# Optimization experiments

Hardware: AMD Instinct MI355X
Metric: run time of the kernel (lower is better)

The kernel has to match this reference:

```python
import math
import jax, jax.numpy as jnp
from jax import lax

D_MODEL = 1024
BATCH = 2
SEQ = 16384
DEPTH = 4
DEC_BATCH = 32
DEC_SEQ = 32
PAST_LEN = 1024

CHUNK = 64
N_META = 16
N_A_LAYERS = DEPTH // 2
N_B_LAYERS = DEPTH - N_A_LAYERS
SSM_GROUP = 16
N_GROUPS = D_MODEL // SSM_GROUP
SSM_STATE = 64
HEAD_DIM = 64
N_HEADS = D_MODEL // HEAD_DIM
N_KV_HEADS = 4
Q_PER_KV = N_HEADS // N_KV_HEADS
WINDOW = 128
LEFT_CHUNKS = WINDOW // CHUNK
BAND = WINDOW + CHUNK
N_BUCKETS = 32
MAX_DISTANCE = 128
D_FF = ((8 * D_MODEL // 3 + 255) // 256) * 256
EPS = 1e-6
NEG = -1e30


F32 = jnp.float32


def rmsnorm(x, g):
    xf = x.astype(F32)
    y = xf * lax.rsqrt(jnp.mean(xf * xf, axis=-1, keepdims=True) + EPS)
    return (y * g.astype(F32)).astype(x.dtype)


def swiglu(x, w_in, w_out):
    gate, up = jnp.split(x @ w_in, 2, axis=-1)
    return (jax.nn.silu(gate) * up) @ w_out


def s5_discretize(a_re, a_im, log_dt, b_re, b_im):
    a_re = a_re.astype(F32)
    a_im = a_im.astype(F32)
    dt = jnp.exp(log_dt.astype(F32))[:, None]
    mag = jnp.exp(a_re * dt)
    ang = a_im * dt
    abar_re = mag * jnp.cos(ang)
    abar_im = mag * jnp.sin(ang)
    num_re = abar_re - 1.0
    num_im = abar_im
    inv = 1.0 / (a_re * a_re + a_im * a_im)
    f_re = (num_re * a_re + num_im * a_im) * inv
    f_im = (num_im * a_re - num_re * a_im) * inv
    b_re = b_re.astype(F32)
    b_im = b_im.astype(F32)
    bbar_re = f_re[..., None] * b_re - f_im[..., None] * b_im
    bbar_im = f_re[..., None] * b_im + f_im[..., None] * b_re
    return abar_re, abar_im, bbar_re, bbar_im


def _linrec_combine(e1, e2):
    a1r, a1i, b1r, b1i = e1
    a2r, a2i, b2r, b2i = e2
    return (a2r * a1r - a2i * a1i, a2r * a1i + a2i * a1r,
            a2r * b1r - a2i * b1i + b2r, a2r * b1i + a2i * b1r + b2i)


def s5_block(u, h_re, h_im, disc, c_re, c_im, d_skip):
    abar_re, abar_im, bbar_re, bbar_im = disc
    bu_re = jnp.einsum('blgc,gpc->blgp', u, bbar_re)
    bu_im = jnp.einsum('blgc,gpc->blgp', u, bbar_im)
    first_re = abar_re * h_re - abar_im * h_im + bu_re[:, 0]
    first_im = abar_re * h_im + abar_im * h_re + bu_im[:, 0]
    bu_re = bu_re.at[:, 0].set(first_re)
    bu_im = bu_im.at[:, 0].set(first_im)
    a_re = jnp.broadcast_to(abar_re, bu_re.shape)
    a_im = jnp.broadcast_to(abar_im, bu_im.shape)
    _, _, hs_re, hs_im = lax.associative_scan(_linrec_combine, (a_re, a_im, bu_re, bu_im), axis=1)
    y = (jnp.einsum('blgp,gcp->blgc', hs_re, c_re)
         - jnp.einsum('blgp,gcp->blgc', hs_im, c_im) + d_skip * u)
    return y, hs_re[:, -1], hs_im[:, -1]


def s5_scan(u, h_re, h_im, disc, c_re, c_im, d_skip, block):
    bsz, length = u.shape[:2]
    nb = length // block
    ub = jnp.swapaxes(u.reshape(bsz, nb, block, N_GROUPS, SSM_GROUP), 0, 1)

    def step(carry, u_blk):
        y, hr, hi = s5_block(u_blk, carry[0], carry[1], disc, c_re, c_im, d_skip)
        return (hr, hi), y

    (h_re, h_im), ys = lax.scan(step, (h_re, h_im), ub)
    return jnp.swapaxes(ys, 0, 1).reshape(bsz, length, D_MODEL), h_re, h_im


def a_layer(x, h_re, h_im, l, block, ssm, norm_mix, norm_ffn, w_ffn_in, w_ffn_out):
    a_re, a_im, log_dt, b_re, b_im, c_re, c_im, d_skip, w_glu = ssm
    disc = s5_discretize(a_re[l], a_im[l], log_dt[l], b_re[l], b_im[l])
    bsz, length, _ = x.shape
    u = rmsnorm(x, norm_mix[l]).astype(F32).reshape(bsz, length, N_GROUPS, SSM_GROUP)
    y, h_re, h_im = s5_scan(u, h_re.astype(F32), h_im.astype(F32), disc,
                            c_re[l].astype(F32), c_im[l].astype(F32), d_skip[l].astype(F32), block)
    val, gate = jnp.split(jax.nn.gelu(y).astype(x.dtype) @ w_glu[l], 2, axis=-1)
    x = x + val * jax.nn.sigmoid(gate)
    x = x + swiglu(rmsnorm(x, norm_ffn[l]), w_ffn_in[l], w_ffn_out[l])
    return x, h_re, h_im


def shared_kv(x, norm_kv, w_kv, k_norm):
    k, v = jnp.split(rmsnorm(x, norm_kv) @ w_kv, 2, axis=-1)
    k = k.reshape(*x.shape[:-1], N_KV_HEADS, HEAD_DIM)
    v = v.reshape(*x.shape[:-1], N_KV_HEADS, HEAD_DIM)
    return rmsnorm(k, k_norm), v


def rel_bucket(rel):
    half = N_BUCKETS // 2
    max_exact = half // 2
    n = jnp.abs(rel)
    nf = jnp.maximum(n, 1).astype(F32)
    large = max_exact + (jnp.log(nf / max_exact) / math.log(MAX_DISTANCE / max_exact)
                         * (half - max_exact)).astype(jnp.int32)
    large = jnp.minimum(large, half - 1)
    return jnp.where(rel > 0, half, 0) + jnp.where(n < max_exact, n, large)


def rel_bias_lookup(rel, rel_bias):
    b = rel_bias.astype(F32)[rel_bucket(rel)]
    b = b.reshape(*rel.shape, N_KV_HEADS, Q_PER_KV)
    return jnp.moveaxis(b, 1, -1)


def queries(xn, w_q_l, q_norm_l):
    q = (xn @ w_q_l).reshape(*xn.shape[:-1], N_KV_HEADS, Q_PER_KV, HEAD_DIM)
    return rmsnorm(q, q_norm_l).astype(F32) * (HEAD_DIM ** -0.5)


def sink_attention(q, k_meta, v_meta, k, v, bias_meta, bias_band, band_mask, sinks):
    lm = jnp.einsum('...qkgd,mkd->...qkgm', q, k_meta.astype(F32)) + bias_meta
    lb = jnp.einsum('...qkgd,...skd->...qkgs', q, k.astype(F32)) + bias_band
    lb = jnp.where(band_mask, lb, NEG)
    s = sinks.astype(F32).reshape(N_KV_HEADS, Q_PER_KV, 1)
    m = jnp.maximum(jnp.maximum(lm.max(-1, keepdims=True), lb.max(-1, keepdims=True)), s)
    pm = jnp.exp(lm - m)
    pb = jnp.exp(lb - m)
    den = pm.sum(-1, keepdims=True) + pb.sum(-1, keepdims=True) + jnp.exp(s - m)
    out = (jnp.einsum('...qkgm,mkd->...qkgd', pm, v_meta.astype(F32))
           + jnp.einsum('...qkgs,...skd->...qkgd', pb, v.astype(F32)))
    return out / den


def window_attention_prompt(xn, w_q_l, q_norm_l, sinks_l, w_o_l, k_fr, v_fr, k_meta, v_meta, rel_bias):
    bsz, seq, _ = xn.shape
    nc = seq // CHUNK
    q = queries(xn, w_q_l, q_norm_l).reshape(bsz, nc, CHUNK, N_KV_HEADS, Q_PER_KV, HEAD_DIM)
    pad = ((0, 0), (WINDOW, 0), (0, 0), (0, 0))
    kp = jnp.pad(k_fr, pad).reshape(bsz, nc + LEFT_CHUNKS, CHUNK, N_KV_HEADS, HEAD_DIM)
    vp = jnp.pad(v_fr, pad).reshape(bsz, nc + LEFT_CHUNKS, CHUNK, N_KV_HEADS, HEAD_DIM)
    k_band = jnp.concatenate([kp[:, i:i + nc] for i in range(LEFT_CHUNKS + 1)], axis=2)
    v_band = jnp.concatenate([vp[:, i:i + nc] for i in range(LEFT_CHUNKS + 1)], axis=2)
    qi = jnp.arange(CHUNK)
    sj = jnp.arange(BAND)
    bias_band = rel_bias_lookup(sj[None, :] - WINDOW - qi[:, None], rel_bias)
    t = jnp.arange(seq)
    mj = jnp.arange(N_META)
    bias_meta = rel_bias_lookup(mj[None, :] - N_META - t[:, None], rel_bias).reshape(
        nc, CHUNK, N_KV_HEADS, Q_PER_KV, N_META)
    key_chunk = jnp.arange(nc)[:, None] - LEFT_CHUNKS + sj[None, :] // CHUNK
    mask = (key_chunk >= 0)[:, None, None, None, :]
    out = sink_attention(q, k_meta, v_meta, k_band, v_band, bias_meta, bias_band, mask, sinks_l)
    return out.reshape(bsz, seq, N_HEADS * HEAD_DIM).astype(xn.dtype) @ w_o_l


def window_attention_sample(xn, w_q_l, q_norm_l, sinks_l, w_o_l, cache_k, cache_v, k_new, v_new,
                            k_meta, v_meta, rel_bias):
    bsz, ds, _ = xn.shape
    q = queries(xn, w_q_l, q_norm_l)
    k = jnp.concatenate([cache_k.astype(k_new.dtype), k_new], axis=1)
    v = jnp.concatenate([cache_v.astype(v_new.dtype), v_new], axis=1)
    qi = jnp.arange(ds)
    sj = jnp.arange(WINDOW + ds)
    bias_band = rel_bias_lookup(sj[None, :] - WINDOW - qi[:, None], rel_bias)
    t = PAST_LEN + qi
    mj = jnp.arange(N_META)
    bias_meta = rel_bias_lookup(mj[None, :] - N_META - t[:, None], rel_bias)
    out = sink_attention(q, k_meta, v_meta, k, v, bias_meta, bias_band, jnp.asarray(True), sinks_l)
    return out.reshape(bsz, ds, N_HEADS * HEAD_DIM).astype(xn.dtype) @ w_o_l


def setup_inputs(seed: int = 0) -> dict:
    key = jax.random.key(seed)
    k = jax.random.split(key, 28)

    def nrm(kk, shape, scale):
        return jax.random.normal(kk, shape, F32) * scale

    def gain(kk, shape):
        return 1.0 + 0.02 * jax.random.normal(kk, shape, F32)

    na, nb, g, p, c = N_A_LAYERS, N_B_LAYERS, N_GROUPS, SSM_STATE, SSM_GROUP
    hd_all = N_HEADS * HEAD_DIM
    kv_all = N_KV_HEADS * HEAD_DIM
    n_idx = jnp.arange(p, dtype=F32)
    return {
        "x_prompt": nrm(k[0], (BATCH, SEQ, D_MODEL), 1.0),
        "x_sample": nrm(k[1], (DEC_BATCH, DEC_SEQ, D_MODEL), 1.0),
        "state_ssm_re": nrm(k[2], (na, DEC_BATCH, g, p), 0.1),
        "state_ssm_im": nrm(k[3], (na, DEC_BATCH, g, p), 0.1),
        "cache_k": nrm(k[4], (DEC_BATCH, WINDOW, N_KV_HEADS, HEAD_DIM), 1.0),
        "cache_v": nrm(k[5], (DEC_BATCH, WINDOW, N_KV_HEADS, HEAD_DIM), 1.0),
        "meta_tokens": nrm(k[6], (N_META, D_MODEL), 1.0),
        "norm_mix": gain(k[7], (DEPTH, D_MODEL)),
        "norm_ffn": gain(k[8], (DEPTH, D_MODEL)),
        "ssm_a_re": -0.5 + nrm(k[9], (na, g, p), 0.01),
        "ssm_a_im": math.pi * n_idx + nrm(k[10], (na, g, p), 0.01),
        "ssm_log_dt": jax.random.uniform(k[11], (na, g), F32, math.log(1e-3), math.log(1e-1)),
        "ssm_b_re": nrm(k[12], (na, g, p, c), (2 * c) ** -0.5),
        "ssm_b_im": nrm(k[13], (na, g, p, c), (2 * c) ** -0.5),
        "ssm_c_re": nrm(k[14], (na, g, c, p), 2.0 * p ** -0.5),
        "ssm_c_im": nrm(k[15], (na, g, c, p), 2.0 * p ** -0.5),
        "ssm_d": nrm(k[16], (na, g, c), 0.5),
        "w_glu": nrm(k[17], (na, D_MODEL, 2 * D_MODEL), D_MODEL ** -0.5),
        "w_ffn_in": nrm(k[18], (DEPTH, D_MODEL, 2 * D_FF), D_MODEL ** -0.5),
        "w_ffn_out": nrm(k[19], (DEPTH, D_FF, D_MODEL), D_FF ** -0.5),
        "norm_kv": gain(k[20], (D_MODEL,)),
        "w_kv": nrm(k[21], (D_MODEL, 2 * kv_all), D_MODEL ** -0.5),
# ... rest of the reference not shown
```

## Files before the change

kernel.hip:

```cpp
#include <hip/hip_runtime.h>
#include <hip/hip_cooperative_groups.h>
#include <cstdio>
#include <cstdint>
namespace cg = cooperative_groups;

typedef unsigned short bf16_t;
typedef short bf16x8 __attribute__((ext_vector_type(8)));
typedef float f32x4 __attribute__((ext_vector_type(4)));
typedef float f32x16 __attribute__((ext_vector_type(16)));
typedef unsigned u32x4 __attribute__((ext_vector_type(4)));
typedef unsigned u32x2 __attribute__((ext_vector_type(2)));

constexpr int D = 1024, SEQ = 16384, NB = 2, DB = 32, DS = 32, FF = 2816;
constexpr int R_PROMPT = 0, R_SAMPLE = 32768, R_META = 33792, R_REAL = 33808, R_PAD = 34048;
constexpr int NTM = R_PAD / 256;
constexpr int NCH = 2 * 1025 + 64, NCH_PAD = 2304;
constexpr int KROWS = 32768 + 32 * 160 + 16;
constexpr int KS_BASE = 32768, KM_BASE = 32768 + 5120;
constexpr size_t VT_S = (size_t)2 * 4 * 64 * 16384, VT_M = VT_S + (size_t)32 * 4 * 64 * 160;

constexpr size_t O_YP = 0, O_YS = 33554432, O_PRE = O_YS + 1048576, O_PIM = O_PRE + 16384, O_PK = O_PIM + 16384, O_PV = O_PK + 65536,
                 O_SRE = O_PV + 65536, O_SIM = O_SRE + 262144, O_SK = O_SIM + 262144, O_SV = O_SK + 262144, O_END = O_SV + 262144;

constexpr size_t al(size_t x) { return (x + 255) & ~(size_t)255; }
constexpr size_t W_XMETA = 0;
constexpr size_t W_XB = al(W_XMETA + (size_t)256 * D * 4);
constexpr size_t W_RS = al(W_XB + (size_t)R_PAD * D * 2);
constexpr size_t W_UB = al(W_RS + (size_t)R_PAD * 4);
constexpr size_t W_YG = al(W_UB + (size_t)R_PAD * D * 2);
constexpr size_t W_SB = al(W_YG + (size_t)R_PAD * D * 2);
constexpr size_t W_HIN = al(W_SB + (size_t)NCH_PAD * 8192 * 4);
constexpr size_t W_KB = al(W_HIN + (size_t)NCH_PAD * 8192 * 2);
constexpr size_t W_VT = al(W_KB + (size_t)(KROWS + 16) * 256 * 2);
constexpr size_t W_WGLU = al(W_VT + (size_t)(KROWS + 16) * 256 * 2);
constexpr size_t W_WIN = al(W_WGLU + (size_t)2 * 2048 * 1024 * 2);
constexpr size_t W_WOUT = al(W_WIN + (size_t)4 * 5632 * 1024 * 2);
constexpr size_t W_WQKV = al(W_WOUT + (size_t)4 * 1024 * FF * 2);
constexpr size_t W_WO = al(W_WQKV + (size_t)2560 * 1024 * 2);
constexpr size_t W_BS1 = al(W_WO + (size_t)2 * 1024 * 1024 * 2);
constexpr size_t W_BS3 = al(W_BS1 + (size_t)2 * 8192 * 512 * 2);
constexpr size_t W_A16 = al(W_BS3 + (size_t)2 * 16384 * 384 * 2);
constexpr size_t W_BAR = al(W_A16 + (size_t)2 * 64 * 64 * 8);
constexpr size_t W_END = al(W_BAR + (size_t)4096 * 4);
constexpr size_t W_HB = W_UB;
constexpr size_t W_KVRAW = W_SB;
constexpr size_t W_PART = W_UB + (size_t)R_PAD * FF * 2;
constexpr int SPLIT_ROW0 = 32768, SPLIT_ROWS = R_PAD - 32768, SPLIT_PM0 = 128;
static_assert(W_PART + (size_t)11 * SPLIT_ROWS * D * 4 <= W_KB, "partials overlay");
static_assert((size_t)R_PAD * FF * 2 <= W_HIN - W_UB, "hb overlay");
static_assert((size_t)R_PAD * 512 * 4 <= W_HIN - W_SB, "kvraw overlay");
static_assert(W_END <= (size_t)512 * 1024 * 1024, "workspace");

constexpr int LDS_BYTES = 147456;
constexpr int XB_LDS_OFF = LDS_BYTES - 16;
constexpr int PROBE = 0;

struct Params {
  const float* in[28];
  float* out;
  unsigned char* ws;
};

extern __shared__ __attribute__((aligned(16))) unsigned char shm[];

__device__ __forceinline__ unsigned cvt_pk_bf16(float lo, float hi) { unsigned r; asm volatile("v_cvt_pk_bf16_f32 %0, %1, %2" : "=v"(r) : "v"(lo), "v"(hi)); return r; }
__device__ __forceinline__ bf16_t f2bf(float f) { return (bf16_t)(cvt_pk_bf16(f, 0.f) & 0xffffu); }
__device__ __forceinline__ float bf2f(unsigned b) { return __uint_as_float(b << 16); }
__device__ __forceinline__ f32x4 unpack4(u32x2 r) { return (f32x4){__uint_as_float(r.x << 16), __uint_as_float(r.x & 0xffff0000u), __uint_as_float(r.y << 16), __uint_as_float(r.y & 0xffff0000u)}; }
__device__ __forceinline__ float shx(float v, int o, int lane) { return __int_as_float(__builtin_amdgcn_ds_bpermute((lane ^ o) << 2, __float_as_int(v))); }
__device__ __forceinline__ float wave_sum(float v, int lane) {
#pragma unroll
  for (int o = 1; o < 64; o <<= 1) v += shx(v, o, lane);
  return v;
}
__device__ __forceinline__ int tid_o() { int t = threadIdx.x; asm volatile("" : "+v"(t)); return t; }
__device__ __forceinline__ int bid_o() { int b = blockIdx.x; asm volatile("" : "+s"(b)); return b; }
__device__ __forceinline__ int gdim_o() { int b = gridDim.x; asm volatile("" : "+s"(b)); return b; }
__device__ __forceinline__ float sigmoidf_(float x) { return __builtin_amdgcn_rcpf(1.f + __expf(-x)); }
__device__ __forceinline__ float gelu_tanh(float x) {
  const float x2 = x * x;
  const float w = x * (-2.302208198f - 0.102943242f * x2);
  return x * __builtin_amdgcn_rcpf(1.f + __builtin_amdgcn_exp2f(w));
}
__device__ __forceinline__ float* xrow_ptr(const Params& p, int row) {
  return row < R_META ? p.out + (size_t)row * D : (float*)(p.ws + W_XMETA) + (size_t)(row - R_META) * D;
}
__device__ __forceinline__ const float* xsrc_ptr(const Params& p, int row) {
  return row < R_SAMPLE ? p.in[0] + (size_t)row * D : row < R_META ? p.in[1] + (size_t)(row - R_SAMPLE) * D : row < R_REAL ? p.in[6] + (size_t)(row - R_META) * D : nullptr;
}
__device__ __forceinline__ int chunk_row(int cgi) {
  if (cgi >= NCH) cgi = 0;
  if (cgi < 2050) { const int b = cgi >= 1025 ? 1 : 0; const int c = cgi - b * 1025; return c == 0 ? R_META : b * SEQ + (c - 1) * 16; }
  return R_SAMPLE + (cgi - 2050) * 16;
}

#define LAS __attribute__((address_space(3)))
constexpr int BM = 256, BK = 64, HALF = 128, HTB = HALF * BK * 2;
__device__ __forceinline__ int lds_byte(int r, int c) {
  int st = (r >> 4) * 2 + (c >> 5), rr = r & 15, cc = c & 31, ob = rr * 64 + cc * 2;
  return st * 1024 + (ob ^ (((ob >> 9) & 1) << 5));
}
__device__ __forceinline__ void stage_rc(int b, int& R, int& C) {
  int st = b / 1024, sb = b % 1024, swz = sb ^ (((sb >> 9) & 1) << 5);
  R = (st >> 1) * 16 + swz / 64; C = (st & 1) * 32 + (swz % 64) / 2;
}

typedef f32x4 acc_t[2][2][4][2];

struct ARow {
  const char* base; unsigned hstep; unsigned voff[2];
  __device__ __forceinline__ void init(const bf16_t* A, int lda, int brow) {
    base = (const char*)(A + (size_t)brow * lda); hstep = (unsigned)HALF * lda * 2u;
#pragma unroll
    for (int i = 0; i < 2; ++i) { int R, C; stage_rc(tid_o() * 16 + i * 8192, R, C); voff[i] = (unsigned)(R * lda + C) * 2u; }
  }
  __device__ __forceinline__ const char* ptr(int h, int i, int kt) const { return base + (size_t)h * hstep + (size_t)kt * 128 + voff[i]; }
};
struct AS1 {
  const char* ub; unsigned voff[2][2]; int pn;
  __device__ __forceinline__ void init(const bf16_t* u, int brow, int pn_) {
    ub = (const char*)u; pn = pn_;
#pragma unroll
    for (int h = 0; h < 2; ++h)
#pragma unroll
      for (int i = 0; i < 2; ++i) { int R, C; stage_rc(tid_o() * 16 + i * 8192, R, C);
        voff[h][i] = (unsigned)(chunk_row(brow + h * 128 + R) + (C >> 4)) * 2048u + (unsigned)(C & 15) * 2u; }
  }
  __device__ __forceinline__ const char* ptr(int h, int i, int kt) const { return ub + (size_t)((pn * 2 + (kt >> 2)) * 32 + (kt & 3) * 8192) + voff[h][i]; }
};
struct AS3 {
  const char* ub; const char* hin; unsigned voffu[2][2], voffh[2][2]; int g;
  __device__ __forceinline__ void init(const bf16_t* u, const bf16_t* hn, int brow, int g_) {
    ub = (const char*)u; hin = (const char*)hn; g = g_;
#pragma unroll
    for (int h = 0; h < 2; ++h)
#pragma unroll
      for (int i = 0; i < 2; ++i) { int R, C; stage_rc(tid_o() * 16 + i * 8192, R, C);
        int cgi = brow + h * 128 + R; if (cgi >= NCH) cgi = 0;
        voffu[h][i] = (unsigned)cgi * 32768u + (unsigned)C * 2u;
        voffh[h][i] = (unsigned)cgi * 16384u + (unsigned)C * 2u; }
  }
  __device__ __forceinline__ const char* ptr(int h, int i, int kt) const {
    return kt < 4 ? ub + (size_t)(g * 512 + kt * 128) + voffu[h][i] : hin + (size_t)(g * 256 + (kt - 4) * 128) + voffh[h][i];
  }
};

template <class AF>
__device__ __forceinline__ void gemm_mainloop(acc_t& acc, const AF& A, const bf16_t* Bt, int K, int bcol, int nt) {
  LAS unsigned char* lds = (LAS unsigned char*)shm;
  const int tid = tid_o(), wid = __builtin_amdgcn_readfirstlane(tid >> 6), lane = tid & 63, wr = wid >> 2, wc = wid & 3, fr = lane & 15, fq = lane >> 4;
  unsigned voffB[2];
#pragma unroll
  for (int i = 0; i < 2; ++i) { int R, C; stage_rc(tid * 16 + i * 8192, R, C); voffB[i] = (unsigned)(R * K + C) * 2u; }
  const char* cB = (const char*)(Bt + (size_t)bcol * K);
  const size_t hstepB = (size_t)HALF * K * 2;
  const unsigned ldsw = (unsigned)wid * 1024u;
  const int aoff = lds_byte(wr * 64 + fr, fq * 8), boff = lds_byte(wc * 32 + fr, fq * 8);
#define SA(b, h) (((b) * 2 + (h)) * HTB)
#define SB(b, h) ((4 + (b) * 2 + (h)) * HTB)
#define STAGE_A(bufoff, h, kt) do { _Pragma("unroll") for (int _i = 0; _i < 2; ++_i) \
    __builtin_amdgcn_global_load_lds((const unsigned*)A.ptr(h, _i, kt), (LAS unsigned*)(lds + (bufoff) + ldsw + _i * 8192), 16, 0, 0); } while (0)
#define STAGE_B(bufoff, h, kt) do { _Pragma("unroll") for (int _i = 0; _i < 2; ++_i) \
    __builtin_amdgcn_global_load_lds((const unsigned*)(cB + (size_t)(h) * hstepB + (size_t)(kt) * 128 + voffB[_i]), (LAS unsigned*)(lds + (bufoff) + ldsw + _i * 8192), 16, 0, 0); } while (0)
#define LDA(dst, b, h) do { _Pragma("unroll") for (int m = 0; m < 4; ++m) _Pragma("unroll") for (int k = 0; k < 2; ++k) dst[m][k] = *(const LAS bf16x8*)(lds + SA(b, h) + aoff + m * 2048 + k * 1024); } while (0)
#define LDB(dst, b, h) do { _Pragma("unroll") for (int n = 0; n < 2; ++n) _Pragma("unroll") for (int k = 0; k < 2; ++k) dst[n][k] = *(const LAS bf16x8*)(lds + SB(b, h) + boff + n * 2048 + k * 1024); } while (0)
#define MMA(ai, bj, At_, Bt_) do { __builtin_amdgcn_s_setprio(1); _Pragma("unroll") for (int m = 0; m < 4; ++m) _Pragma("unroll") for (int n = 0; n < 2; ++n) _Pragma("unroll") for (int k = 0; k < 2; ++k) \
      acc[ai][bj][m][n] = __builtin_amdgcn_mfma_f32_16x16x32_bf16(Bt_[n][k], At_[m][k], acc[ai][bj][m][n], 0, 0, 0); \
    __builtin_amdgcn_s_setprio(0); } while (0)
#define WAIT_V(n) asm volatile("s_waitcnt vmcnt(" #n ")" ::: "memory")
#define WAIT_L(n) asm volatile("s_waitcnt lgkmcnt(" #n ")" ::: "memory")
#define BAR __builtin_amdgcn_s_barrier()
#define SCHED __builtin_amdgcn_sched_barrier(0)
#pragma unroll
  for (int a = 0; a < 2; ++a)
#pragma unroll
    for (int b = 0; b < 2; ++b)
#pragma unroll
      for (int m = 0; m < 4; ++m)
#pragma unroll
        for (int n = 0; n < 2; ++n) acc[a][b][m][n] = (f32x4){0.f, 0.f, 0.f, 0.f};
  bf16x8 At[4][2], B0[2][2], B1[2][2];
  STAGE_B(SB(0, 0), 0, 0); STAGE_A(SA(0, 0), 0, 0); STAGE_B(SB(0, 1), 1, 0); STAGE_A(SA(0, 1), 1, 0);
  if (wr == 1) BAR;
  WAIT_V(4); BAR;
  STAGE_B(SB(1, 0), 0, 1); STAGE_A(SA(1, 0), 0, 1); STAGE_B(SB(1, 1), 1, 1);
  WAIT_V(6); BAR;
#pragma unroll 1
  for (int t = 0; t < nt - 2; t += 2) {
    LDB(B0, 0, 0); SCHED; LDA(At, 0, 0); STAGE_A(SA(1, 1), 1, t + 1);
    WAIT_L(8); BAR; WAIT_L(0); MMA(0, 0, At, B0); BAR; SCHED;
    LDB(B1, 0, 1); STAGE_B(SB(0, 0), 0, t + 2);
    BAR; WAIT_L(0); MMA(0, 1, At, B1); BAR;
    LDA(At, 0, 1); STAGE_A(SA(0, 0), 0, t + 2);
    BAR; WAIT_L(0); MMA(1, 0, At, B0); BAR; SCHED;
    STAGE_B(SB(0, 1), 1, t + 2);
    WAIT_V(6); BAR; MMA(1, 1, At, B1); BAR;
    LDB(B0, 1, 0); SCHED; LDA(At, 1, 0); STAGE_A(SA(0, 1), 1, t + 2);
    WAIT_L(8); BAR; WAIT_L(0); MMA(0, 0, At, B0); BAR; SCHED;
    LDB(B1, 1, 1); STAGE_B(SB(1, 0), 0, t + 3);
    BAR; WAIT_L(0); MMA(0, 1, At, B1); BAR;
    LDA(At, 1, 1); STAGE_A(SA(1, 0), 0, t + 3);
    BAR; WAIT_L(0); MMA(1, 0, At, B0); BAR; SCHED;
    STAGE_B(SB(1, 1), 1, t + 3);
    WAIT_V(6); BAR; MMA(1, 1, At, B1); BAR;
  }
  { LDB(B0, 0, 0); LDA(At, 0, 0); STAGE_A(SA(1, 1), 1, nt - 1);
    BAR; WAIT_L(0); MMA(0, 0, At, B0); BAR;
    LDB(B1, 0, 1); BAR; WAIT_L(0); MMA(0, 1, At, B1); BAR;
    LDA(At, 0, 1); WAIT_V(4); BAR; WAIT_L(0); MMA(1, 0, At, B0); MMA(1, 1, At, B1); BAR; }
  { LDB(B0, 1, 0); LDA(At, 1, 0); WAIT_V(2); BAR; WAIT_L(0); MMA(0, 0, At, B0); BAR;
    LDB(B1, 1, 1); WAIT_V(0); BAR; WAIT_L(0); MMA(0, 1, At, B1); BAR;
    LDA(At, 1, 1); BAR; WAIT_L(0); MMA(1, 0, At, B0); MMA(1, 1, At, B1); BAR; }
  if (wr == 0) BAR;
#undef SA
#undef SB
}


#define XB_TMO      128
#define XB_XCNT(j)  (256  + 64 * (j))
#define XB_XSUB(j)  (1280 + 64 * (j))
#define XB_XGEN(j)  (2304 + 64 * (j))
#define XB_TOP      3328
#define XB_TOPGEN   3392
#define XCD_BAR_WORDS 3456
#define XB_SPIN_CAP (1u << 18)
__device__ __forceinline__ unsigned xb_ld(unsigned* p)              { return __hip_atomic_load(p, __ATOMIC_RELAXED, __HIP_MEMORY_SCOPE_AGENT); }
__device__ __forceinline__ unsigned xb_add(unsigned* p, unsigned v) { return __hip_atomic_fetch_add(p, v, __ATOMIC_RELAXED, __HIP_MEMORY_SCOPE_AGENT); }
__device__ __forceinline__ unsigned xb_xcc_id() { return (unsigned)__builtin_amdgcn_s_getreg((3 << 11) | 20) & 0xFu; }
#define XB_SPIN(cond, bar) do { unsigned _sp = 0; while (cond) { __builtin_amdgcn_s_sleep(1); \
    if ((++_sp & 255u) == 0u) { if (xb_ld(&(bar)[XB_TMO])) break; if (_sp > XB_SPIN_CAP) { atomicAdd(&(bar)[XB_TMO], 1u); break; } } } } while (0)
struct XcdBarrier { unsigned* bar; unsigned x; volatile LAS unsigned* st; };
__device__ __forceinline__ XcdBarrier xcd_barrier_post(unsigned* bar, volatile LAS unsigned* st) {
  XcdBarrier b; b.bar = bar; b.x = xb_xcc_id(); b.st = st;
  if (threadIdx.x == 0) (void)xb_add(&bar[XB_XCNT(b.x)], 1u);
  return b;
}
__device__ __forceinline__ void xcd_barrier_complete(unsigned* bar, unsigned x, unsigned& nloc, unsigned& nx) {
  const unsigned G = gridDim.x * gridDim.y * gridDim.z;
  unsigned sum, cnt, mine, sp = 0u;
  for (;;) {
    sum = 0u; cnt = 0u; mine = 0u;
#pragma unroll
    for (unsigned j = 0; j < 16; ++j) { const unsigned c = xb_ld(&bar[XB_XCNT(j)]); sum += c; cnt += (c > 0u) ? 1u : 0u; mine = (j == x) ? c : mine; }
    if (sum == G) break;
    __builtin_amdgcn_s_sleep(1);
    if ((++sp & 255u) == 0u) { if (xb_ld(&bar[XB_TMO])) break; if (sp > XB_SPIN_CAP) { atomicAdd(&bar[XB_TMO], 1u); break; } }
  }
  nloc = mine > 0u ? mine : 1u; nx = cnt > 0u ? cnt : 1u;
}
__device__ __forceinline__ void xcd_barrier(unsigned char* ws_) {
  XcdBarrier b; b.bar = (unsigned*)(ws_ + W_BAR); b.x = xb_xcc_id(); b.st = (volatile LAS unsigned*)((LAS unsigned char*)shm + XB_LDS_OFF);
  asm volatile("s_waitcnt vmcnt(0)" ::: "memory");
  __syncthreads();
  if (threadIdx.x == 0) {
    unsigned* bar = b.bar;
    __builtin_amdgcn_s_waitcnt(0);
    unsigned nloc = b.st[0], nx = b.st[1];
    if (nloc == 0u) { xcd_barrier_complete(bar, b.x, nloc, nx); b.st[0] = nloc; b.st[1] = nx; }
    const unsigned old = xb_add(&bar[XB_XSUB(b.x)], 1u);
    const unsigned gen = old / nloc;
    if (old + 1u == (gen + 1u) * nloc) {
      __builtin_amdgcn_fence(__ATOMIC_RELEASE, "agent");
      asm volatile("s_waitcnt vmcnt(0)" ::: "memory");
      const unsigned og = xb_add(&bar[XB_TOP], 1u);
      const unsigned tg = og / nx;
      if (og + 1u == (tg + 1u) * nx) xb_add(&bar[XB_TOPGEN], 1u);
      else XB_SPIN(xb_ld(&bar[XB_TOPGEN]) == tg, bar);
      __builtin_amdgcn_fence(__ATOMIC_ACQUIRE, "agent");
      xb_add(&bar[XB_XGEN(b.x)], 1u);
      asm volatile("s_waitcnt vmcnt(0)" ::: "memory");
    } else {
      XB_SPIN(xb_ld(&bar[XB_XGEN(b.x)]) == gen, bar);
      __builtin_amdgcn_fence(__ATOMIC_ACQUIRE, "agent");
      asm volatile("s_waitcnt vmcnt(0)" ::: "memory");
    }
  }
  __syncthreads();
}

__device__ __forceinline__ bool tile_at(long L, int nM, int nN, int& pm, int& pn) {
  const int nwg = nM * nN;
  if (L >= nwg) return false;
  int wgid = (int)L;
  { const int q = nwg / 8, r = nwg % 8, xcd = wgid % 8, off = wgid / 8; wgid = (xcd < r ? xcd * (q + 1) : r * (q + 1) + (xcd - r) * q) + off; }
  const int nig = 8 * nN, gid = wgid / nig, fm = gid * 8, gsz = (nM - fm) < 8 ? (nM - fm) : 8;
  pm = fm + ((wgid % nig) % gsz); pn = (wgid % nig) / gsz;
  return true;
}
__device__ __forceinline__ bool tile_next(int it, int nM, int nN, int& pm, int& pn) { return tile_at((long)it * gdim_o() + bid_o(), nM, nN, pm, pn); }

#define EPI_ROWS_BEGIN \
  const int wid = tid_o() >> 6, lane = tid_o() & 63, wr = wid >> 2, wc = wid & 3, fr = lane & 15, fq = lane >> 4; \
  _Pragma("unroll") for (int ai = 0; ai < 2; ++ai) _Pragma("unroll") for (int m = 0; m < 4; ++m) { \
    const int row = brow + ai * 128 + wr * 64 + m * 16 + fr;
#define EPI_ROWS_END }

enum { G_GLU = 0, G_FFIN = 1, G_RESID = 2, G_QKV = 3, G_S1 = 4, G_S3 = 5 };

template <int MODE>
__device__ __forceinline__ void gemm_phase(const Params& p, const bf16_t* A, int lda, const bf16_t* Bt, int N, int K, int first = 0) {
  const int nM = (MODE == G_S1 || MODE == G_S3) ? NCH_PAD / 256 : NTM, nN = N / 256, nt = K / BK;
  unsigned char* ws = p.ws;
  const int G = gdim_o(), ks = nt / 4, nsplit = (NTM - SPLIT_PM0) * nN * ks, nMw = (MODE == G_RESID) ? SPLIT_PM0 : nM;
  const int nfull_it = (nMw * nN + G - 1) / G;
#pragma unroll 1
  for (int it = 0;; ++it) {
    int pm, pn; bool split = false; int kt0 = 0, ntu = nt, ksi = 0;
    if (MODE == G_RESID && it >= nfull_it) {
      const int u = (it - nfull_it) * G + bid_o();
      if (u >= nsplit) break;
      ksi = u % ks; const int tq = u / ks; pn = tq % nN; pm = SPLIT_PM0 + tq / nN;
      split = true; kt0 = ksi * 4; ntu = 4;
    } else if (!tile_next(it, nMw, nN, pm, pn)) { if (MODE == G_RESID) continue; else break; }
    const int brow = pm * 256, bcol = pn * 256;
    float rsv[8];
    if (MODE == G_FFIN || MODE == G_QKV) {
      const int tid_ = tid_o(), wr_ = (tid_ >> 6) >> 2, fr_ = tid_ & 15;
      const float* rsp = (const float*)(ws + W_RS) + brow + wr_ * 64 + fr_;
#pragma unroll
      for (int q = 0; q < 8; ++q) rsv[q] = rsp[(q >> 2) * 128 + (q & 3) * 16];
    }
    acc_t acc;
    if (MODE == G_S1) { ARow af; af.init((const bf16_t*)(ws + W_UB) + pn * 512, 16384, brow); gemm_mainloop(acc, af, Bt, K, bcol, nt); }
    else if (MODE == G_S3) { AS3 af; af.init((const bf16_t*)(ws + W_UB), (const bf16_t*)(ws + W_HIN), brow, pn); gemm_mainloop(acc, af, Bt, K, bcol, nt); }
    else { ARow af; af.init(A + kt0 * BK, lda, brow); gemm_mainloop(acc, af, Bt + kt0 * BK, K, bcol, ntu); }
    if (MODE == G_GLU) {
      bf16_t* xb = (bf16_t*)(ws + W_XB);
      EPI_ROWS_BEGIN
        bf16_t* xr = xb + (size_t)row * D;
        const int oc = (bcol >> 1) + wc * 32 + fq * 8;
        f32x4 x0, x1;
        if (first & 1) { const float* xs = xsrc_ptr(p, row); x0 = xs ? *(const f32x4*)(xs + oc) : (f32x4){0.f, 0.f, 0.f, 0.f}; x1 = xs ? *(const f32x4*)(xs + oc + 4) : (f32x4){0.f, 0.f, 0.f, 0.f}; }
        else { const u32x4 raw = *(const u32x4*)(xr + oc); x0 = unpack4((u32x2){raw.x, raw.y}); x1 = unpack4((u32x2){raw.z, raw.w}); }
#pragma unroll
        for (int j = 0; j < 4; ++j) { x0[j] += acc[ai][0][m][0][j] * sigmoidf_(acc[ai][1][m][0][j]); x1[j] += acc[ai][0][m][1][j] * sigmoidf_(acc[ai][1][m][1][j]); }
        u32x4 o; o.x = cvt_pk_bf16(x0[0], x0[1]); o.y = cvt_pk_bf16(x0[2], x0[3]); o.z = cvt_pk_bf16(x1[0], x1[1]); o.w = cvt_pk_bf16(x1[2], x1[3]);
        *(u32x4*)(xr + oc) = o;
      EPI_ROWS_END
    } else if (MODE == G_FFIN) {
      bf16_t* hb = (bf16_t*)(ws + W_HB); const float* rs = (const float*)(ws + W_RS);
      EPI_ROWS_BEGIN
        const float s = rsv[ai * 4 + m];
        const int oc = (bcol >> 1) + wc * 32 + fq * 8;
        float hv[8];
#pragma unroll
        for (int n = 0; n < 2; ++n)
#pragma unroll
          for (int j = 0; j < 4; ++j) { const float gt = acc[ai][0][m][n][j] * s, up = acc[ai][1][m][n][j] * s; hv[n * 4 + j] = gt * sigmoidf_(gt) * up; }
        u32x4 o; o.x = cvt_pk_bf16(hv[0], hv[1]); o.y = cvt_pk_bf16(hv[2], hv[3]); o.z = cvt_pk_bf16(hv[4], hv[5]); o.w = cvt_pk_bf16(hv[6], hv[7]);
        *(u32x4*)(hb + (size_t)row * FF + oc) = o;
      EPI_ROWS_END
    } else if (MODE == G_RESID) {
      bf16_t* xb = (bf16_t*)(ws + W_XB);
      EPI_ROWS_BEGIN
        bf16_t* xr = xb + (size_t)row * D;
#pragma unroll
        for (int bj = 0; bj < 2; ++bj)
#pragma unroll
          for (int n = 0; n < 2; ++n) {
            const int oc = bcol + bj * 128 + wc * 32 + n * 16 + fq * 4;
            if (split) {
              *(f32x4*)((float*)(ws + W_PART) + ((size_t)ksi * SPLIT_ROWS + (row - SPLIT_ROW0)) * D + oc) = acc[ai][bj][m][n];
            } else {
              f32x4 x = unpack4(*(const u32x2*)(xr + oc));
              x += acc[ai][bj][m][n];
              if (first & 2) *(f32x4*)(xrow_ptr(p, row) + oc) = x;
              else { u32x2 o; o.x = cvt_pk_bf16(x[0], x[1]); o.y = cvt_pk_bf16(x[2], x[3]); *(u32x2*)(xr + oc) = o; }
            }
          }
      EPI_ROWS_END
    } else if (MODE == G_QKV) {
      bf16_t* qb = (bf16_t*)(ws + W_UB); float* kv = (float*)(ws + W_KVRAW); const float* rs = (const float*)(ws + W_RS);
      EPI_ROWS_BEGIN
        const float s = rsv[ai * 4 + m];
#pragma unroll
        for (int bj = 0; bj < 2; ++bj)
#pragma unroll
          for (int n = 0; n < 2; ++n) {
            const int oc = bcol + bj * 128 + wc * 32 + n * 16 + fq * 4;
            const f32x4 v = acc[ai][bj][m][n] * s;
            if (bcol < 1024) { u32x2 o; o.x = cvt_pk_bf16(v[0], v[1]); o.y = cvt_pk_bf16(v[2], v[3]); *(u32x2*)(qb + (size_t)row * D + oc) = o; }
            else *(f32x4*)(kv + (size_t)row * 512 + (oc - 1024)) = v;
          }
      EPI_ROWS_END
    } else if (MODE == G_S1) {
      float* sb = (float*)(ws + W_SB);
      EPI_ROWS_BEGIN
#pragma unroll
        for (int bj = 0; bj < 2; ++bj)
#pragma unroll
          for (int n = 0; n < 2; ++n) {
            const int oc = bcol + bj * 128 + wc * 32 + n * 16 + fq * 4;
            *(f32x4*)(sb + (size_t)row * 8192 + oc) = acc[ai][bj][m][n];
          }
      EPI_ROWS_END
    } else if (MODE == G_S3) {
      bf16_t* yg = (bf16_t*)(ws + W_YG);
      EPI_ROWS_BEGIN
        const bool valid = row < NCH && row != 1025;
        const int tr = chunk_row(row);
        if (valid) {
#pragma unroll
          for (int bj = 0; bj < 2; ++bj)
#pragma unroll
            for (int n = 0; n < 2; ++n) {
              const int t = bj * 8 + wc * 2 + n;
              const f32x4 v = acc[ai][bj][m][n];
              u32x2 o; o.x = cvt_pk_bf16(gelu_tanh(v[0]), gelu_tanh(v[1])); o.y = cvt_pk_bf16(gelu_tanh(v[2]), gelu_tanh(v[3]));
              *(u32x2*)(yg + (size_t)(tr + t) * D + pn * 16 + fq * 4) = o;
            }
        }
      EPI_ROWS_END
    }
    __builtin_amdgcn_s_barrier();
  }
}

__device__ __forceinline__ int perm32(int rho) { return 8 * ((rho & 15) >> 2) + 4 * (rho >> 4) + (rho & 3); }
__device__ __forceinline__ int srccol(int np, int mode, int Nh) {
  if (mode == 0) return np;
  const int t256 = np >> 8, r = np & 255, bj = r >> 7, r128 = r & 127, out = t256 * 128 + (r128 & ~31) + perm32(r128 & 31);
  return bj ? Nh + out : out;
}
__device__ __forceinline__ void transpose_tile(const float* W, int K, int N, bf16_t* Wt, int np0, int k0, int mode, int Nh, const float* gain) {
  float* tile = (float*)shm;
  const int tid = tid_o(), c4 = tid & 63, r0 = tid >> 6;
  const int sc = srccol(np0 + c4 * 4, mode, Nh);
  f32x4 v[8];
#pragma unroll
  for (int q = 0; q < 8; ++q) v[q] = *(const f32x4*)(W + (size_t)(k0 + r0 + q * 8) * N + sc);
#pragma unroll
  for (int q = 0; q < 8; ++q) { const int r = r0 + q * 8; const float g = gain ? gain[k0 + r] : 1.f; float* t = tile + r * 257 + c4 * 4; t[0] = v[q].x * g; t[1] = v[q].y * g; t[2] = v[q].z * g; t[3] = v[q].w * g; }
  __syncthreads();
#pragma unroll
  for (int q = 0; q < 4; ++q) {
    const int e = tid + q * 512, n = e & 255, ks = e >> 8;
    const float* s = tile + (ks * 8) * 257 + n;
    u32x4 o; o.x = cvt_pk_bf16(s[0], s[257]); o.y = cvt_pk_bf16(s[2 * 257], s[3 * 257]); o.z = cvt_pk_bf16(s[4 * 257], s[5 * 257]); o.w = cvt_pk_bf16(s[6 * 257], s[7 * 257]);
    *(u32x4*)(Wt + (size_t)(np0 + n) * K + k0 + ks * 8) = o;
  }
  __syncthreads();
}

__device__ __forceinline__ void weights_phase(const Params& p) {
  unsigned char* ws = p.ws;
  const int total = 2 * 128 + 4 * 352 + 4 * 176 + 64 + 32 + 64 + 2 * 64;
  unsigned* qctr = (unsigned*)(ws + W_BAR) + 3600;
  volatile LAS int* qslot = (volatile LAS int*)((LAS unsigned char*)shm + XB_LDS_OFF + 8);
  for (;;) {
    __syncthreads();
    if (tid_o() == 0) *qslot = (int)__hip_atomic_fetch_add(qctr, 1u, __ATOMIC_RELAXED, __HIP_MEMORY_SCOPE_AGENT);
    __syncthreads();
    const int t = *qslot;
    if (t >= total) break;
    int r = t; const float* W; int K, N, mode = 0, Nh = 0; const float* gain = nullptr; bf16_t* dst;
    if (r < 256) { const int l = r / 128; r -= l * 128; W = p.in[17] + (size_t)l * 1024 * 2048; K = 1024; N = 2048; mode = 1; Nh = 1024; dst = (bf16_t*)(ws + W_WGLU) + (size_t)l * 2048 * 1024; }
    else if ((r -= 256) < 1408) { const int l = r / 352; r -= l * 352; W = p.in[18] + (size_t)l * 1024 * 5632; K = 1024; N = 5632; mode = 1; Nh = FF; gain = p.in[8] + l * D; dst = (bf16_t*)(ws + W_WIN) + (size_t)l * 5632 * 1024; }
    else if ((r -= 1408) < 704) { const int l = r / 176; r -= l * 176; W = p.in[19] + (size_t)l * FF * 1024; K = FF; N = 1024; dst = (bf16_t*)(ws + W_WOUT) + (size_t)l * 1024 * FF; }
    else if ((r -= 704) < 64) { W = p.in[23]; K = 1024; N = 1024; gain = p.in[7] + 2 * D; dst = (bf16_t*)(ws + W_WQKV); }
    else if ((r -= 64) < 32) { W = p.in[21]; K = 1024; N = 512; gain = p.in[20]; dst = (bf16_t*)(ws + W_WQKV) + (size_t)1024 * 1024; }
    else if ((r -= 32) < 64) { W = p.in[23] + (size_t)1024 * 1024; K = 1024; N = 1024; gain = p.in[7] + 3 * D; dst = (bf16_t*)(ws + W_WQKV) + (size_t)1536 * 1024; }
    else { r -= 64; const int l = r / 64; r -= l * 64; W = p.in[26] + (size_t)l * 1024 * 1024; K = 1024; N = 1024; dst = (bf16_t*)(ws + W_WO) + (size_t)l * 1024 * 1024; }
    const int nkt = K / 64, kt = r % nkt, nb = r / nkt;
    transpose_tile(W, K, N, dst, nb * 256, kt * 64, mode, Nh, gain);
  }
}

__device__ __forceinline__ void s5_matrices(const Params& p, int l, int g) {
  float* L = (float*)shm;
  float* apr = L;
  float* api = apr + 64 * 17;
  float* bbr = api + 64 * 17;
  float* bbi = bbr + 1024;
  float* ccr = bbi + 1024;
  float* cci = ccr + 1024;
  float* fre = cci + 1024;
  float* fim = fre + 64;
  float* Kv = fim + 64;
  const int tid = tid_o();
  unsigned char* ws = p.ws;
  const size_t lg = (size_t)l * 64 + g;
  if (tid < 64) {
    const int pp = tid;
    const double dt = exp((double)p.in[11][lg]);
    const double are = p.in[9][lg * 64 + pp], aim = p.in[10][lg * 64 + pp];
    const double mg = exp(are * dt), an = aim * dt, br = mg * cos(an), bi = mg * sin(an);
    { double pr = 1.0, pi = 0.0;
      for (int j = 0; j <= 16; ++j) { apr[pp * 17 + j] = (float)pr; api[pp * 17 + j] = (float)pi; const double t = pr * br - pi * bi; pi = pr * bi + pi * br; pr = t; } }
    const double nr = br - 1.0, ni = bi, inv = 1.0 / (are * are + aim * aim);
    fre[pp] = (float)((nr * are + ni * aim) * inv); fim[pp] = (float)((ni * are - nr * aim) * inv);
    float* a16 = (float*)(ws + W_A16) + (lg * 64 + pp) * 2;
    a16[0] = apr[pp * 17 + 16]; a16[1] = api[pp * 17 + 16];
  }
  __syncthreads();
  for (int e = tid; e < 1024; e += 512) {
    const int pp = e >> 4;
    const float br = p.in[12][lg * 1024 + e], bi = p.in[13][lg * 1024 + e];
    bbr[e] = fre[pp] * br - fim[pp] * bi; bbi[e] = fre[pp] * bi + fim[pp] * br;
    ccr[e] = p.in[14][lg * 1024 + e]; cci[e] = p.in[15][lg * 1024 + e];
  }
  __syncthreads();
  for (int e = tid; e < 4096; e += 512) {
    const int j = e >> 8, cp = (e >> 4) & 15, c = e & 15;
    float s = 0.f;
    for (int pp = 0; pp < 64; ++pp) {
      const float xr = ccr[cp * 64 + pp] * apr[pp * 17 + j] - cci[cp * 64 + pp] * api[pp * 17 + j];
      const float xi = ccr[cp * 64 + pp] * api[pp * 17 + j] + cci[cp * 64 + pp] * apr[pp * 17 + j];
      s += xr * bbr[pp * 16 + c] - xi * bbi[pp * 16 + c];
    }
    if (j == 0 && cp == c) s += p.in[16][lg * 16 + c];
    Kv[e] = s;
  }
  __syncthreads();
  bf16_t* bs3 = (bf16_t*)(ws + W_BS3) + ((size_t)l * 16384 + (size_t)g * 256) * 384;
  for (int e = tid; e < 256 * 48; e += 512) {
// ... 524 lines not shown
```

Before: 3.961 ms.

## Restructure GEMM main loop into four-phase pipeline with dummy tail prefetch

```diff
diff --git a/kernel.hip b/kernel.hip
--- a/kernel.hip
+++ b/kernel.hip
@@ -180,38 +180,27 @@
 #pragma unroll
         for (int n = 0; n < 2; ++n) acc[a][b][m][n] = (f32x4){0.f, 0.f, 0.f, 0.f};
   bf16x8 At[4][2], B0[2][2], B1[2][2];
-  STAGE_B(SB(0, 0), 0, 0); STAGE_A(SA(0, 0), 0, 0); STAGE_B(SB(0, 1), 1, 0); STAGE_A(SA(0, 1), 1, 0);
+  STAGE_B(SB(0, 0), 0, 0); STAGE_B(SB(0, 1), 1, 0); STAGE_A(SA(0, 0), 0, 0); STAGE_A(SA(0, 1), 1, 0);
   if (wr == 1) BAR;
-  WAIT_V(4); BAR;
+  WAIT_V(2); BAR;
   STAGE_B(SB(1, 0), 0, 1); STAGE_A(SA(1, 0), 0, 1); STAGE_B(SB(1, 1), 1, 1);
   WAIT_V(6); BAR;
 #pragma unroll 1
-  for (int t = 0; t < nt - 2; t += 2) {
-    LDB(B0, 0, 0); SCHED; LDA(At, 0, 0); STAGE_A(SA(1, 1), 1, t + 1);
-    WAIT_L(8); BAR; WAIT_L(0); MMA(0, 0, At, B0); BAR; SCHED;
-    LDB(B1, 0, 1); STAGE_B(SB(0, 0), 0, t + 2);
-    BAR; WAIT_L(0); MMA(0, 1, At, B1); BAR;
-    LDA(At, 0, 1); STAGE_A(SA(0, 0), 0, t + 2);
-    BAR; WAIT_L(0); MMA(1, 0, At, B0); BAR; SCHED;
-    STAGE_B(SB(0, 1), 1, t + 2);
-    WAIT_V(6); BAR; MMA(1, 1, At, B1); BAR;
-    LDB(B0, 1, 0); SCHED; LDA(At, 1, 0); STAGE_A(SA(0, 1), 1, t + 2);
-    WAIT_L(8); BAR; WAIT_L(0); MMA(0, 0, At, B0); BAR; SCHED;
-    LDB(B1, 1, 1); STAGE_B(SB(1, 0), 0, t + 3);
-    BAR; WAIT_L(0); MMA(0, 1, At, B1); BAR;
-    LDA(At, 1, 1); STAGE_A(SA(1, 0), 0, t + 3);
-    BAR; WAIT_L(0); MMA(1, 0, At, B0); BAR; SCHED;
-    STAGE_B(SB(1, 1), 1, t + 3);
-    WAIT_V(6); BAR; MMA(1, 1, At, B1); BAR;
-  }
-  { LDB(B0, 0, 0); LDA(At, 0, 0); STAGE_A(SA(1, 1), 1, nt - 1);
-    BAR; WAIT_L(0); MMA(0, 0, At, B0); BAR;
-    LDB(B1, 0, 1); BAR; WAIT_L(0); MMA(0, 1, At, B1); BAR;
-    LDA(At, 0, 1); WAIT_V(4); BAR; WAIT_L(0); MMA(1, 0, At, B0); MMA(1, 1, At, B1); BAR; }
-  { LDB(B0, 1, 0); LDA(At, 1, 0); WAIT_V(2); BAR; WAIT_L(0); MMA(0, 0, At, B0); BAR;
-    LDB(B1, 1, 1); WAIT_V(0); BAR; WAIT_L(0); MMA(0, 1, At, B1); BAR;
-    LDA(At, 1, 1); BAR; WAIT_L(0); MMA(1, 0, At, B0); MMA(1, 1, At, B1); BAR; }
+  for (int t = 0; t < nt; t += 2) {
+    const bool last = (t == nt - 2);
+    const int k2 = last ? 0 : t + 2, k3 = k2 + 1;
+    LDB(B0, 0, 0); LDB(B1, 0, 1); SCHED; LDA(At, 0, 0); STAGE_A(SA(1, 1), 1, t + 1);
+    WAIT_V(8); WAIT_L(0); BAR; MMA(0, 0, At, B0); MMA(0, 1, At, B1); BAR; SCHED;
+    LDA(At, 0, 1); STAGE_B(SB(0, 0), 0, k2); STAGE_B(SB(0, 1), 1, k2); STAGE_A(SA(0, 0), 0, k2);
+    WAIT_V(8); WAIT_L(0); BAR; MMA(1, 0, At, B0); MMA(1, 1, At, B1); BAR; SCHED;
+    LDB(B0, 1, 0); LDB(B1, 1, 1); SCHED; LDA(At, 1, 0); STAGE_A(SA(0, 1), 1, k2);
+    WAIT_V(8); WAIT_L(0); BAR; MMA(0, 0, At, B0); MMA(0, 1, At, B1); BAR; SCHED;
+    LDA(At, 1, 1); STAGE_B(SB(1, 0), 0, k3); STAGE_B(SB(1, 1), 1, k3); STAGE_A(SA(1, 0), 0, k3);
+    WAIT_V(8); WAIT_L(0); BAR; MMA(1, 0, At, B0); MMA(1, 1, At, B1); BAR; SCHED;
+  }
+  WAIT_V(0);
   if (wr == 0) BAR;
+  BAR;
 #undef SA
 #undef SB
 }
```

Result: no change. 3.903 ms (-1.5%).
